# Optimization experiments

Hardware: AMD Instinct MI355X
Metric: run time of the kernel (lower is better)

The kernel has to match this reference:

```python
import jax, jax.numpy as jnp
from jax import lax

D_MODEL = 1024
BATCH = 4
SEQ = 8192
DEPTH = 4

GRID_W = 64
CTX_LEN = 256
N_MIXERS = 3
Q_BLOCK = 128
ROPE_THETA = 10000.0
NORM_EPS = 1e-6

GQA_HEAD_DIM = 128
GQA_HEADS = D_MODEL // GQA_HEAD_DIM
GQA_KV_HEADS = GQA_HEADS // 4
GQA_GROUP = GQA_HEADS // GQA_KV_HEADS
GQA_WIDTH = GQA_HEADS * GQA_HEAD_DIM
GQA_KV_WIDTH = GQA_KV_HEADS * GQA_HEAD_DIM
GQA_PROJ = 2 * GQA_WIDTH + 2 * GQA_KV_WIDTH

NA_HEAD_DIM = 64
NA_HEADS = D_MODEL // NA_HEAD_DIM
NA_WIDTH = NA_HEADS * NA_HEAD_DIM
NA_KH = 8
NA_KW = 16
NA_PROJ = 4 * NA_WIDTH

MLA_HEADS = 8
MLA_Q_LORA = 512
MLA_KV_LORA = 256
MLA_NOPE = 128
MLA_ROPE = 64
MLA_V = 128
MLA_WIDTH = MLA_HEADS * MLA_V
MLA_PROJ = MLA_Q_LORA + MLA_KV_LORA + MLA_ROPE + MLA_WIDTH


def rms_norm(x, g):
    xf = x.astype(jnp.float32)
    y = xf * lax.rsqrt(jnp.mean(xf * xf, axis=-1, keepdims=True) + NORM_EPS)
    return (y * g.astype(jnp.float32)).astype(x.dtype)


def axial_rope_tables(n_tok, rot_dim):
    n_freq = rot_dim // 4
    inv = ROPE_THETA ** (-jnp.arange(n_freq, dtype=jnp.float32) / n_freq)
    t = jnp.arange(n_tok)
    row = (t // GRID_W).astype(jnp.float32)
    col = (t % GRID_W).astype(jnp.float32)
    ang_r = row[:, None] * inv
    ang_c = col[:, None] * inv
    ang = jnp.concatenate([ang_r, ang_r, ang_c, ang_c], axis=-1)
    return jnp.cos(ang), jnp.sin(ang)


def apply_axial_rope(x, cos, sin):
    n_freq = x.shape[-1] // 4
    bshape = (cos.shape[0],) + (1,) * (x.ndim - 3) + (cos.shape[1],)
    xs = x.reshape(x.shape[:-1] + (2, 2, n_freq))
    rot = jnp.concatenate([-xs[..., 1:2, :], xs[..., 0:1, :]], axis=-2).reshape(x.shape)
    return x * cos.reshape(bshape).astype(x.dtype) + rot * sin.reshape(bshape).astype(x.dtype)


def blocked_attention(q, k, v, scale):
    b, n_q = q.shape[:2]
    nb = n_q // Q_BLOCK
    qb = jnp.moveaxis(q.reshape((b, nb, Q_BLOCK) + q.shape[2:]), 1, 0)

    def one_block(q_blk):
        s = jnp.einsum('bqkgd,bnkd->bkgqn', q_blk, k, preferred_element_type=jnp.float32) * scale
        p = jax.nn.softmax(s, axis=-1).astype(v.dtype)
        return jnp.einsum('bkgqn,bnkd->bqkgd', p, v)

    o = lax.map(one_block, qb)
    return jnp.moveaxis(o, 0, 1).reshape((b, n_q) + o.shape[3:])


def gqa_axial_mixer(h_lat, h_ctx, w_in, q_g, k_g, w_out, cos, sin, need_ctx):
    def project(h):
        b, n = h.shape[:2]
        q, k, v, g = jnp.split(h @ w_in, [GQA_WIDTH, GQA_WIDTH + GQA_KV_WIDTH, GQA_WIDTH + 2 * GQA_KV_WIDTH], axis=-1)
        q = rms_norm(q.reshape(b, n, GQA_KV_HEADS, GQA_GROUP, GQA_HEAD_DIM), q_g)
        k = rms_norm(k.reshape(b, n, GQA_KV_HEADS, GQA_HEAD_DIM), k_g)
        v = v.reshape(b, n, GQA_KV_HEADS, GQA_HEAD_DIM)
        return q, k, v, g

    q_l, k_l, v_l, g_l = project(h_lat)
    q_c, k_c, v_c, g_c = project(h_ctx)
    q_l = apply_axial_rope(q_l, cos, sin)
    k_l = apply_axial_rope(k_l, cos, sin)
    scale = GQA_HEAD_DIM ** -0.5
    o_l = blocked_attention(q_l, jnp.concatenate([k_c, k_l], axis=1), jnp.concatenate([v_c, v_l], axis=1), scale)
    y_l = (o_l.reshape(h_lat.shape[:2] + (GQA_WIDTH,)) * jax.nn.silu(g_l)) @ w_out
    if not need_ctx:
        return y_l, None
    o_c = blocked_attention(q_c, k_c, v_c, scale)
    y_c = (o_c.reshape(h_ctx.shape[:2] + (GQA_WIDTH,)) * jax.nn.silu(g_c)) @ w_out
    return y_l, y_c


def neighbourhood_mixer(h_lat, h_ctx, w_in, rpb, w_out, need_ctx):
    b, n = h_lat.shape[:2]
    rows = n // GRID_W
    kh = min(NA_KH, rows)
    kw = NA_KW

    def project(h):
        q, k, v, g = jnp.split(h @ w_in, [NA_WIDTH, 2 * NA_WIDTH, 3 * NA_WIDTH], axis=-1)
        sh = h.shape[:2] + (NA_HEADS, NA_HEAD_DIM)
        return q.reshape(sh), k.reshape(sh), v.reshape(sh), g

    q_l, k_l, v_l, g_l = project(h_lat)
    q_c, k_c, v_c, g_c = project(h_ctx)
    grid = (b, rows, GRID_W, NA_HEADS, NA_HEAD_DIM)
    qg, kg, vg = q_l.reshape(grid), k_l.reshape(grid), v_l.reshape(grid)
    scale = NA_HEAD_DIM ** -0.5
    row_start = jnp.clip(jnp.arange(rows) - kh // 2, 0, rows - kh)
    col_idx = jnp.clip(jnp.arange(GRID_W) - kw // 2, 0, GRID_W - kw)[:, None] + jnp.arange(kw)
    col_off = col_idx - jnp.arange(GRID_W)[:, None] + (NA_KW - 1)

    def row_block(r):
        rs = row_start[r]
        q_r = lax.dynamic_index_in_dim(qg, r, axis=1, keepdims=False)
        k_win = lax.dynamic_slice_in_dim(kg, rs, kh, axis=1)[:, :, col_idx]
        v_win = lax.dynamic_slice_in_dim(vg, rs, kh, axis=1)[:, :, col_idx]
        row_off = rs + jnp.arange(kh) - r + (NA_KH - 1)
        bias = rpb[:, row_off[None, :, None], col_off[:, None, :]]
        s_loc = jnp.einsum('bqhd,biqjhd->bhqij', q_r, k_win, preferred_element_type=jnp.float32) * scale + bias
        s_ctx = jnp.einsum('bqhd,bchd->bhqc', q_r, k_c, preferred_element_type=jnp.float32) * scale
        s = jnp.concatenate([s_loc.reshape(b, NA_HEADS, GRID_W, kh * kw), s_ctx], axis=-1)
        p = jax.nn.softmax(s, axis=-1).astype(v_l.dtype)
        p_loc = p[..., :kh * kw].reshape(b, NA_HEADS, GRID_W, kh, kw)
        p_ctx = p[..., kh * kw:]
        return jnp.einsum('bhqij,biqjhd->bqhd', p_loc, v_win) + jnp.einsum('bhqc,bchd->bqhd', p_ctx, v_c)

    o = lax.map(row_block, jnp.arange(rows))
    o = jnp.moveaxis(o, 0, 1).reshape(b, n, NA_WIDTH)
    y_l = (o * jax.nn.silu(g_l)) @ w_out
    if not need_ctx:
        return y_l, None
    o_c = blocked_attention(q_c[:, :, :, None, :], k_c, v_c, scale)
    y_c = (o_c.reshape(h_ctx.shape[:2] + (NA_WIDTH,)) * jax.nn.silu(g_c)) @ w_out
    return y_l, y_c


def mla_mixer(h_lat, h_ctx, w_in, q_g, kv_g, w_uq, w_ukv, w_out, cos, sin, need_ctx):
    def project(h, use_rope):
        b, n = h.shape[:2]
        c_q, c_kv, k_r, g = jnp.split(h @ w_in, [MLA_Q_LORA, MLA_Q_LORA + MLA_KV_LORA, MLA_Q_LORA + MLA_KV_LORA + MLA_ROPE], axis=-1)
        q = (rms_norm(c_q, q_g) @ w_uq).reshape(b, n, MLA_HEADS, MLA_NOPE + MLA_ROPE)
        kv = (rms_norm(c_kv, kv_g) @ w_ukv).reshape(b, n, MLA_HEADS, MLA_NOPE + MLA_V)
        q_nope, q_rope = q[..., :MLA_NOPE], q[..., MLA_NOPE:]
        k_nope, v = kv[..., :MLA_NOPE], kv[..., MLA_NOPE:]
        k_r = k_r[:, :, None, :]
        if use_rope:
            q_rope = apply_axial_rope(q_rope, cos, sin)
            k_r = apply_axial_rope(k_r, cos, sin)
        q = jnp.concatenate([q_nope, q_rope], axis=-1)
        k = jnp.concatenate([k_nope, jnp.broadcast_to(k_r, (b, n, MLA_HEADS, MLA_ROPE))], axis=-1)
        return q, k, v, g

    q_l, k_l, v_l, g_l = project(h_lat, True)
    q_c, k_c, v_c, g_c = project(h_ctx, False)
    scale = (MLA_NOPE + MLA_ROPE) ** -0.5
    o_l = blocked_attention(q_l[:, :, :, None, :], jnp.concatenate([k_c, k_l], axis=1), jnp.concatenate([v_c, v_l], axis=1), scale)
    y_l = (o_l.reshape(h_lat.shape[:2] + (MLA_WIDTH,)) * jax.nn.silu(g_l)) @ w_out
    if not need_ctx:
        return y_l, None
    o_c = blocked_attention(q_c[:, :, :, None, :], k_c, v_c, scale)
    y_c = (o_c.reshape(h_ctx.shape[:2] + (MLA_WIDTH,)) * jax.nn.silu(g_c)) @ w_out
    return y_l, y_c


def setup_inputs(seed: int = 0) -> dict:
    key = jax.random.key(seed)
    ks = jax.random.split(key, 24)
    f32 = jnp.float32
    D = D_MODEL
    n_a = len(range(0, DEPTH, N_MIXERS))
    n_b = len(range(1, DEPTH, N_MIXERS))
    n_c = len(range(2, DEPTH, N_MIXERS))

    def dense(k, shape):
        return jax.random.normal(k, shape, f32) * shape[-2] ** -0.5

    def gain(k, shape):
        return 1.0 + 0.05 * jax.random.normal(k, shape, f32)

    return {
        'x': jax.random.normal(ks[0], (BATCH, SEQ, D), f32),
        'c': jax.random.normal(ks[1], (BATCH, D), f32),
        'ctx': jax.random.normal(ks[2], (BATCH, CTX_LEN, D), f32),
        'c_ctx': jax.random.normal(ks[3], (D,), f32),
        'mod_w': 0.5 * dense(ks[4], (DEPTH, D, 3 * D)),
        'mod_b': 0.01 * jax.random.normal(ks[5], (DEPTH, 3 * D), f32),
        'norm_g': gain(ks[6], (DEPTH, D)),
        'final_g': gain(ks[7], (D,)),
        'ga_w_in': dense(ks[8], (n_a, D, GQA_PROJ)),
        'ga_q_g': gain(ks[9], (n_a, GQA_HEAD_DIM)),
        'ga_k_g': gain(ks[10], (n_a, GQA_HEAD_DIM)),
        'ga_w_out': dense(ks[11], (n_a, GQA_WIDTH, D)),
        'na_w_in': dense(ks[12], (n_b, D, NA_PROJ)),
        'na_rpb': 0.1 * jax.random.normal(ks[13], (n_b, NA_HEADS, 2 * NA_KH - 1, 2 * NA_KW - 1), f32),
        'na_w_out': dense(ks[14], (n_b, NA_WIDTH, D)),
        'mla_w_in': dense(ks[15], (n_c, D, MLA_PROJ)),
        'mla_q_g': gain(ks[16], (n_c, MLA_Q_LORA)),
        'mla_kv_g': gain(ks[17], (n_c, MLA_KV_LORA)),
        'mla_w_uq': dense(ks[18], (n_c, MLA_Q_LORA, MLA_HEADS * (MLA_NOPE + MLA_ROPE))),
        'mla_w_ukv': dense(ks[19], (n_c, MLA_KV_LORA, MLA_HEADS * (MLA_NOPE + MLA_V))),
        'mla_w_out': dense(ks[20], (n_c, MLA_WIDTH, D)),
    }


def reference(x, c, ctx, c_ctx, mod_w, mod_b, norm_g, final_g,
              ga_w_in, ga_q_g, ga_k_g, ga_w_out,
              na_w_in, na_rpb, na_w_out,
              mla_w_in, mla_q_g, mla_kv_g, mla_w_uq, mla_w_ukv, mla_w_out):
    n_lat = x.shape[1]
    cos_a, sin_a = axial_rope_tables(n_lat, GQA_HEAD_DIM)
    cos_m, sin_m = axial_rope_tables(n_lat, MLA_ROPE)
    xc = ctx
    for i in range(DEPTH):
        kind, j = i % N_MIXERS, i // N_MIXERS
        need_ctx = i < DEPTH - 1
        shift, scale, gate = jnp.split(jax.nn.silu(c) @ mod_w[i] + mod_b[i], 3, axis=-1)
        shift_c, scale_c, gate_c = jnp.split(jax.nn.silu(c_ctx) @ mod_w[i] + mod_b[i], 3, axis=-1)
        h = rms_norm(x, norm_g[i]) * (1.0 + scale[:, None]) + shift[:, None]
        hc = rms_norm(xc, norm_g[i]) * (1.0 + scale_c) + shift_c
        if kind == 0:
            y, yc = gqa_axial_mixer(h, hc, ga_w_in[j], ga_q_g[j], ga_k_g[j], ga_w_out[j], cos_a, sin_a, need_ctx)
        elif kind == 1:
            y, yc = neighbourhood_mixer(h, hc, na_w_in[j], na_rpb[j], na_w_out[j], need_ctx)
        else:
            y, yc = mla_mixer(h, hc, mla_w_in[j], mla_q_g[j], mla_kv_g[j], mla_w_uq[j], mla_w_ukv[j], mla_w_out[j], cos_m, sin_m, need_ctx)
        x = x + gate[:, None] * y
        if need_ctx:
            xc = xc + gate_c * yc
    return rms_norm(x, final_g)
```

## Files before the change

kernel.hip:

```cpp
#include <hip/hip_runtime.h>
#include <hip/hip_cooperative_groups.h>
#include <cstdio>
#include <cstring>
namespace cg = cooperative_groups;

#define LAS __attribute__((address_space(3)))
typedef unsigned short bf16_t;
typedef short bf16x8 __attribute__((ext_vector_type(8)));
typedef short s16x4 __attribute__((ext_vector_type(4)));
typedef float f32x4 __attribute__((ext_vector_type(4)));
typedef float f32x16 __attribute__((ext_vector_type(16)));
typedef unsigned u32x4 __attribute__((ext_vector_type(4)));
typedef unsigned u32x2 __attribute__((ext_vector_type(2)));

constexpr int NB = 4, SEQ = 8192, CTX = 256, DM = 1024, TPB = SEQ + CTX, T = NB * TPB;
constexpr int DEPTH = 4;
constexpr float EPS = 1e-6f;
constexpr int NTHREADS = 512;
constexpr int LDS_BYTES = 131072;

constexpr size_t OFF_XSC = 0;
constexpr size_t OFF_HB = OFF_XSC + (size_t)NB * CTX * DM * 4;
constexpr size_t OFF_PJ = OFF_HB + (size_t)T * DM * 2;
constexpr size_t OFF_QM = OFF_PJ + (size_t)T * 4096 * 2;
// ... 230 lines not shown
    for (int a = 0; a < 2; ++a)
#pragma unroll
      for (int b = 0; b < 2; ++b)
#pragma unroll
        for (int m = 0; m < 4; ++m)
#pragma unroll
          for (int n = 0; n < 2; ++n) acc[a][b][m][n] = (f32x4){0.f, 0.f, 0.f, 0.f};
    cur = nxt; cA = nA; cB = nB; ++ui;
  }
  PG8_WAIT_V(0);
  if (wr == 0) PG8_BAR;
  PG8_BAR;
#undef PG8_SA
#undef PG8_SB
#undef PG8_STAGE
#undef PG8_LDA
#undef PG8_LDB
#undef PG8_MMA
#undef PG8_WAIT_V
#undef PG8_WAIT_L
#undef PG8_BAR
#undef PG8_SCHED
}
}

#define SBAR() __builtin_amdgcn_sched_barrier(0)
__device__ __forceinline__ int crow(int r, int hi) { return (r & 3) + 8 * (r >> 2) + 4 * hi; }
constexpr float THR = 8.f;
template <int DQK> struct ScaleOf;
template <> struct ScaleOf<64> { static constexpr float v = 0.125f; };
template <> struct ScaleOf<128> { static constexpr float v = 0.088388347648318440f; };
template <> struct ScaleOf<192> { static constexpr float v = 0.072168783648703220f; };

template <int DQK>
__device__ __forceinline__ void partialSM(f32x16& p0, f32x16& p1, float& m_reg, float& mn, float& alpha) {
  constexpr float SCALE = ScaleOf<DQK>::v, C = SCALE * 1.4426950408889634f;
  float pmax = p0[0];
#pragma unroll
  for (int r = 1; r < 16; ++r) pmax = fmaxf(pmax, p0[r]);
#pragma unroll
  for (int r = 0; r < 16; ++r) pmax = fmaxf(pmax, p1[r]);
  { auto rr = __builtin_amdgcn_permlane32_swap(__float_as_uint(pmax), __float_as_uint(pmax), false, false);
    pmax = fmaxf(__uint_as_float(rr[0]), __uint_as_float(rr[1])); }
  if (__builtin_expect(__all(pmax - m_reg <= THR / SCALE), 1)) { mn = m_reg; alpha = 1.f; }
  else { mn = fmaxf(m_reg, pmax); alpha = __builtin_amdgcn_exp2f((m_reg - mn) * C); m_reg = mn; }
  const float mnC = -mn * C;
#pragma unroll
  for (int r = 0; r < 16; ++r) p0[r] = fmaf(p0[r], C, mnC);
#pragma unroll
  for (int r = 0; r < 16; ++r) p1[r] = fmaf(p1[r], C, mnC);
#pragma unroll
  for (int r = 0; r < 16; ++r) p0[r] = __builtin_amdgcn_exp2f(p0[r]);
}
__device__ __forceinline__ void finishSM(f32x16& p0, f32x16& p1, float alpha, float& l_reg, bf16x8& pa0, bf16x8& pa1, bf16x8& pa2, bf16x8& pa3) {
#pragma unroll
  for (int r = 0; r < 16; ++r) p1[r] = __builtin_amdgcn_exp2f(p1[r]);
  float ps = 0;
#pragma unroll
  for (int r = 0; r < 16; ++r) ps += p0[r];
#pragma unroll
  for (int r = 0; r < 16; ++r) ps += p1[r];
  { auto rr = __builtin_amdgcn_permlane32_swap(__float_as_uint(ps), __float_as_uint(ps), false, false);
    ps = __uint_as_float(rr[0]) + __uint_as_float(rr[1]); }
  l_reg = l_reg * alpha + ps;
#define PK4(P, BASE, OUT) do { unsigned a0 = cvtpk(P[BASE + 0], P[BASE + 1]), a1 = cvtpk(P[BASE + 2], P[BASE + 3]);   \
    unsigned b0 = cvtpk(P[BASE + 4], P[BASE + 5]), b1 = cvtpk(P[BASE + 6], P[BASE + 7]);                              \
    auto r0 = __builtin_amdgcn_permlane32_swap(a0, b0, false, false); auto r1 = __builtin_amdgcn_permlane32_swap(a1, b1, false, false); \
    u32x4 w = {r0[0], r1[0], r0[1], r1[1]}; OUT = *reinterpret_cast<bf16x8*>(&w); } while (0)
  PK4(p0, 0, pa0); PK4(p0, 8, pa1); PK4(p1, 0, pa2); PK4(p1, 8, pa3);
#undef PK4
}
template <int DQK>
__device__ __forceinline__ void qkt(f32x16& p0, f32x16& p1, const char* Ks, const bf16x8* qr, int r32, int hi) {
  constexpr int RB = DQK * 2;
  p0 = f32x16{}; p1 = f32x16{};
#pragma unroll
  for (int d0 = 0; d0 < DQK / 16; ++d0) { const int cb = (d0 * 16 + hi * 8) * 2;
    const int sw = (DQK >= 128 && d0 < 8) ? ((r32 & 15) << 4) : ((r32 & 7) << 4);
    bf16x8 b0 = *reinterpret_cast<const bf16x8*>(Ks + r32 * RB + (cb ^ sw));
    bf16x8 b1 = *reinterpret_cast<const bf16x8*>(Ks + (32 + r32) * RB + (cb ^ sw));
    p0 = __builtin_amdgcn_mfma_f32_32x32x16_bf16(b0, qr[d0], p0, 0, 0, 0);
    p1 = __builtin_amdgcn_mfma_f32_32x32x16_bf16(b1, qr[d0], p1, 0, 0, 0); }
}
template <int NCB> __device__ __forceinline__ int v_st(int k, int c) { const int kk = (k & ~0xC) | ((k & 4) << 1) | ((k & 8) >> 1); return ((kk >> 3) * NCB + (c >> 5)) * 512 + ((kk & 7) * 32 + (c & 31)) * 2; }
__device__ __forceinline__ int v_rd_base(int lane) { return ((lane & 3) << 3) | (((lane >> 2) & 3) << 6) | (((lane >> 4) & 1) << 5) | (((lane >> 5) & 1) << 8); }
template <int OFF> __device__ __forceinline__ s16x4 tr_read(int vb) {
  s16x4 r; asm volatile("ds_read_b64_tr_b16 %0, %1 offset:%2" : "=&v"(r) : "v"(vb), "i"(OFF) : "memory"); return r;
}
template <int NCB, int D0> __device__ __forceinline__ void pv_one(f32x16& od, int vb, bf16x8 pa0, bf16x8 pa1, bf16x8 pa2, bf16x8 pa3) {
#define VOFF(ks, half) (D0 * 512 + (ks) * (NCB * 1024) + (half) * (NCB * 512))
  const s16x4 l0 = tr_read<VOFF(0, 0)>(vb), h0 = tr_read<VOFF(0, 1)>(vb), l1 = tr_read<VOFF(1, 0)>(vb), h1 = tr_read<VOFF(1, 1)>(vb);
  const s16x4 l2 = tr_read<VOFF(2, 0)>(vb), h2 = tr_read<VOFF(2, 1)>(vb), l3 = tr_read<VOFF(3, 0)>(vb), h3 = tr_read<VOFF(3, 1)>(vb);
#undef VOFF
  asm volatile("s_waitcnt lgkmcnt(0)" ::: "memory"); SBAR();
#define PK(L, H) (bf16x8){L[0], L[1], L[2], L[3], H[0], H[1], H[2], H[3]}
  od = __builtin_amdgcn_mfma_f32_32x32x16_bf16(pa0, PK(l0, h0), od, 0, 0, 0);
  od = __builtin_amdgcn_mfma_f32_32x32x16_bf16(pa1, PK(l1, h1), od, 0, 0, 0);
  od = __builtin_amdgcn_mfma_f32_32x32x16_bf16(pa2, PK(l2, h2), od, 0, 0, 0);
  od = __builtin_amdgcn_mfma_f32_32x32x16_bf16(pa3, PK(l3, h3), od, 0, 0, 0);
#undef PK
}
template <int NCB> __device__ __forceinline__ void pv_all(f32x16* o, int vb, bf16x8 pa0, bf16x8 pa1, bf16x8 pa2, bf16x8 pa3) {
  pv_one<NCB, 0>(o[0], vb, pa0, pa1, pa2, pa3); pv_one<NCB, 1>(o[1], vb, pa0, pa1, pa2, pa3);
  if constexpr (NCB == 4) { pv_one<NCB, 2>(o[2], vb, pa0, pa1, pa2, pa3); pv_one<NCB, 3>(o[3], vb, pa0, pa1, pa2, pa3); }
}

template <int DQK, int DV, int MODE, int QPOST, int ldq, int ldk, int ldo>
__device__ __forceinline__ void attn_body_seq(const bf16_t* __restrict__ Qb, const bf16_t* __restrict__ Kp, const bf16_t* __restrict__ K2p, const bf16_t* __restrict__ Vp,
                                              int krow_base, bf16_t* __restrict__ OG, int NT, int na_r0, char* lds, int tid, int dummy, const float* qgain, const float2* qtab, int q_t0) {
  constexpr int NQ = DQK / 16, NCB = DV / 32, SHM_K = 64 * DQK * 2, SHM_V = 64 * DV * 2, RB = DQK * 2;
  constexpr int NKC = DQK / 64, NVC = DV / 64;
  const int wid = tid >> 6, lane = tid & 63, r32 = lane & 31, hi = lane >> 5;
  char* V_lds = lds; char* K_lds = lds + 2 * SHM_V;
  float* wsl = (float*)(lds + 2 * SHM_V + 2 * SHM_K) + wid * 64; float* li_l = wsl; float* al_l = wsl + 32;
  const float* bias_l = (const float*)(lds + 2 * SHM_V + 2 * SHM_K + 8 * 64 * 4);
  float m_reg = -1e30f, l_reg = 0; f32x16 o[NCB]; bf16x8 qr[NQ];
#pragma unroll
  for (int d = 0; d < NCB; ++d) o[d] = f32x16{};
  const bf16_t* Qw = Qb + (size_t)(wid * 32 + r32) * ldq + hi * 8;
#pragma unroll
  for (int d0 = 0; d0 < NQ; ++d0) qr[d0] = *reinterpret_cast<const bf16x8*>(Qw + d0 * 16);
  if constexpr (QPOST == 1) {
    float xq[8][8]; float ss = 0;
#pragma unroll
    for (int d0 = 0; d0 < 8; ++d0)
#pragma unroll
      for (int j = 0; j < 8; ++j) { xq[d0][j] = bf2f(qr[d0][j]); ss += xq[d0][j] * xq[d0][j]; }
    { auto rr = __builtin_amdgcn_permlane32_swap(__float_as_uint(ss), __float_as_uint(ss), false, false); ss = __uint_as_float(rr[0]) + __uint_as_float(rr[1]); }
    const float rstd = rsqrtf(ss * (1.f / 128.f) + EPS);
#pragma unroll
    for (int d0 = 0; d0 < 8; ++d0) { const f32x4 g0 = *(const f32x4*)(qgain + d0 * 16 + hi * 8), g1 = *(const f32x4*)(qgain + d0 * 16 + hi * 8 + 4);
#pragma unroll
      for (int j = 0; j < 4; ++j) { xq[d0][j] *= rstd * g0[j]; xq[d0][4 + j] *= rstd * g1[j]; } }
    if (q_t0 >= 0) { const int t = q_t0 + wid * 32 + r32, prow = t >> 6, pcol = t & 63;
#pragma unroll
      for (int dd = 0; dd < 4; ++dd) { const int d0 = (dd & 1) + (dd >> 1) * 4, pos = (dd >> 1) ? pcol : prow; const float2* tp = qtab + pos * 32 + (d0 & 1) * 16 + hi * 8;
#pragma unroll
        for (int j = 0; j < 8; ++j) { const float2 cs = tp[j]; const float x0 = xq[d0][j], x1 = xq[d0 + 2][j]; xq[d0][j] = x0 * cs.x - x1 * cs.y; xq[d0 + 2][j] = x1 * cs.x + x0 * cs.y; } } }
#pragma unroll
    for (int d0 = 0; d0 < 8; ++d0) qr[d0] = pack8(xq[d0]);
  }
  if constexpr (DQK == 192) {
    if (q_t0 >= 0) { const int t = q_t0 + wid * 32 + r32, prow = t >> 6, pcol = t & 63;
#pragma unroll
      for (int ax = 0; ax < 2; ++ax) { const float2* tp = qtab + (ax ? pcol : prow) * 16 + hi * 8; float y0[8], y1[8];
#pragma unroll
        for (int j = 0; j < 8; ++j) { const float2 cs = tp[j]; const float x0 = bf2f(qr[8 + 2 * ax][j]), x1 = bf2f(qr[9 + 2 * ax][j]); y0[j] = x0 * cs.x - x1 * cs.y; y1[j] = x1 * cs.x + x0 * cs.y; }
        qr[8 + 2 * ax] = pack8(y0); qr[9 + 2 * ax] = pack8(y1); } }
  }
  const int sr = tid >> 4, sc = (tid & 15) * 8, sr8 = tid >> 3, sc8 = (tid & 7) * 8;
  const int vb0 = (int)(uintptr_t)V_lds + v_rd_base(lane);
  auto tile_row = [&](int j) -> int {
    if constexpr (MODE == 0) return krow_base + j * 64;
    else { if (j < 4) return krow_base + j * 64; int kr = na_r0 - 8 + j; kr = kr < 0 ? 0 : (kr > 127 ? 127 : kr); return krow_base + CTX + kr * 64; }
  };
  auto na_mask = [&](f32x16& p0, f32x16& p1, int j) {
    if constexpr (MODE == 1) {
      if (j >= 4) {
        const int krraw = na_r0 - 8 + j, r = na_r0 + (wid >> 1);
        int rs = r - 4; rs = rs < 0 ? 0 : (rs > 120 ? 120 : rs);
        const float NINF = -__builtin_inff();
        if (krraw < rs || krraw >= rs + 8) {
#pragma unroll
          for (int q = 0; q < 16; ++q) { p0[q] = NINF; p1[q] = NINF; }
        } else {
          const float* brow = bias_l + (krraw - r + 7) * 32;
          const int c = (wid & 1) * 32 + r32; int cs = c - 8; cs = cs < 0 ? 0 : (cs > 48 ? 48 : cs);
#pragma unroll
          for (int q = 0; q < 16; ++q) {
            const int k0 = crow(q, hi), k1 = 32 + k0;
            int i0 = k0 - c + 15, i1 = k1 - c + 15; i0 = i0 < 0 ? 0 : (i0 > 30 ? 30 : i0); i1 = i1 < 0 ? 0 : (i1 > 30 ? 30 : i1);
            const float b0 = brow[i0], b1 = brow[i1];
            p0[q] = (k0 >= cs && k0 < cs + 16) ? p0[q] + b0 : NINF;
            p1[q] = (k1 >= cs && k1 < cs + 16) ? p1[q] + b1 : NINF;
          }
        }
      }
    }
  };
  bf16x8 sk[NKC], sv[NVC];
#define SLOAD(j) do { const size_t kr_ = (size_t)tile_row(j);                                                                      \
    if constexpr (DQK >= 128) { sk[0] = *reinterpret_cast<const bf16x8*>(Kp + (kr_ + sr) * ldk + sc); sk[1] = *reinterpret_cast<const bf16x8*>(Kp + (kr_ + 32 + sr) * ldk + sc); } \
    if constexpr (DQK == 192) sk[2] = *reinterpret_cast<const bf16x8*>(K2p + (kr_ + sr8) * ldk + sc8);                                       \
    if constexpr (DQK == 64) sk[0] = *reinterpret_cast<const bf16x8*>(Kp + (kr_ + sr8) * ldk + sc8);                                         \
    if constexpr (DV == 128) { sv[0] = *reinterpret_cast<const bf16x8*>(Vp + (kr_ + sr) * ldk + sc); sv[1] = *reinterpret_cast<const bf16x8*>(Vp + (kr_ + 32 + sr) * ldk + sc); } \
    else sv[0] = *reinterpret_cast<const bf16x8*>(Vp + (kr_ + sr8) * ldk + sc8); } while (0)
#define KSW(row, colB) ((row) * RB + ((colB) ^ ((((DQK >= 128) && ((colB) < 256)) ? ((row) & 15) : ((row) & 7)) << 4)))
#define SWRITE(b) do {                                                                                                                          \
    if constexpr (DV == 128) { *(bf16x8*)(V_lds + (b) * SHM_V + v_st<NCB>(sr, sc)) = sv[0]; *(bf16x8*)(V_lds + (b) * SHM_V + v_st<NCB>(32 + sr, sc)) = sv[1]; } \
    else *(bf16x8*)(V_lds + (b) * SHM_V + v_st<NCB>(sr8, sc8)) = sv[0];                                                                        \
    if constexpr (DQK >= 128) { *(bf16x8*)(K_lds + (b) * SHM_K + KSW(sr, sc * 2)) = sk[0]; *(bf16x8*)(K_lds + (b) * SHM_K + KSW(32 + sr, sc * 2)) = sk[1]; } \
    if constexpr (DQK == 192) *(bf16x8*)(K_lds + (b) * SHM_K + KSW(sr8, 256 + sc8 * 2)) = sk[2];                                              \
    if constexpr (DQK == 64) *(bf16x8*)(K_lds + (b) * SHM_K + KSW(sr8, sc8 * 2)) = sk[0]; } while (0)
  SLOAD(0); asm volatile("s_waitcnt vmcnt(0)" ::: "memory"); SWRITE(0); __syncthreads();
  for (int j = 0; j < NT; ++j) {
    const int bsel = j & 1;
    if (j + 1 < NT) SLOAD(j + 1);
    SBAR();
    bool skip = false;
    if constexpr (MODE == 1) { if (j >= 4) { const int krraw = na_r0 - 8 + j, r = na_r0 + (wid >> 1); int rs = r - 4; rs = rs < 0 ? 0 : (rs > 120 ? 120 : rs); skip = (krraw < rs) || (krraw >= rs + 8); } }
    if (!skip) {
    f32x16 p0, p1; float mn, al; bf16x8 pa0, pa1, pa2, pa3;
    qkt<DQK>(p0, p1, K_lds + bsel * SHM_K, qr, r32, hi);
    na_mask(p0, p1, j);
    partialSM<DQK>(p0, p1, m_reg, mn, al);
    finishSM(p0, p1, al, l_reg, pa0, pa1, pa2, pa3);
    if (__any(al < 1.f)) { if (hi == 0) al_l[r32] = al; asm volatile("s_waitcnt lgkmcnt(0)" ::: "memory");
#pragma unroll
      for (int d = 0; d < NCB; ++d)
#pragma unroll
        for (int r = 0; r < 16; ++r) o[d][r] *= al_l[crow(r, hi)]; }
    SBAR();
    pv_all<NCB>(o, vb0 + bsel * SHM_V, pa0, pa1, pa2, pa3);
    }
    if (j + 1 < NT) SWRITE(bsel ^ 1);
    __syncthreads();
  }
  if (dummy) { if (l_reg == 123.456f) OG[tid] = (bf16_t)(cvtpk(o[0][0], o[1][3]) & 0xffffu); return; }
  if (hi == 0) li_l[r32] = l_reg; asm volatile("s_waitcnt lgkmcnt(0)" ::: "memory");
  float rli[16];
#pragma unroll
  for (int r = 0; r < 16; ++r) rli[r] = __builtin_amdgcn_rcpf(li_l[crow(r, hi)]);
  bf16_t* Ow = OG + (size_t)(wid * 32) * ldo;
#pragma unroll
  for (int r = 0; r < 16; ++r) { const int orow = crow(r, hi);
#pragma unroll
    for (int d0 = 0; d0 < NCB; ++d0) { bf16_t* pp = Ow + (size_t)orow * ldo + d0 * 32 + r32;
      const float g = bf2f((short)*pp); const float v = o[d0][r] * rli[r] * silu_f(g);
      *pp = (bf16_t)(cvtpk(v, v) & 0xffffu); } }
#undef SLOAD
#undef SWRITE
#undef KSW
}

__device__ __forceinline__ void phase_pre(KP p, char* lds, const int tid) {
  float* tl = (float*)lds;
  for (int tt = blockIdx.x; tt < WTAB.ntiles; tt += gridDim.x) {
    int di = 0;
    for (int i = 1; i < NWD; ++i) if (tt >= WTAB.d[i].tile0) di = i;
    const WDesc wd = WTAB.d[di];
    const float* src = p->in[wd.in_idx] + wd.src_off; bf16_t* dst = (bf16_t*)(p->ws + OFF_W) + wd.dst_off; const int K = wd.K, N = wd.N, local = tt - wd.tile0;
    const int nkt = K >> 6, kt = local % nkt, ntile = local / nkt;
    const int kk = tid >> 3, n8 = (tid & 7) * 8;
    f32x4 a = {0.f, 0.f, 0.f, 0.f}, b = a;
    if (ntile * 64 < N) { const float* sp = src + (size_t)(kt * 64 + kk) * N + ntile * 64 + n8; a = *(const f32x4*)sp; b = *(const f32x4*)(sp + 4); }
    __syncthreads();
#pragma unroll
    for (int i = 0; i < 4; ++i) { tl[(n8 + i) * 65 + kk] = a[i]; tl[(n8 + 4 + i) * 65 + kk] = b[i]; }
    __syncthreads();
    const int n = tid >> 3, k8 = (tid & 7) * 8; float v[8];
#pragma unroll
    for (int i = 0; i < 8; ++i) v[i] = tl[n * 65 + k8 + i];
    *(bf16x8*)(dst + (size_t)(ntile * 64 + n) * K + kt * 64 + k8) = pack8(v);
  }
  float* part = (float*)(p->ws + OFF_MODP);
  for (int it = blockIdx.x; it < 4 * 16 * 6; it += gridDim.x) {
    const int nb = it % 6, kc = (it / 6) & 15, layer = it / 96;
    __syncthreads();
// ... 118 lines not shown
    bf16x8 rq[2], rkv[2], rr[2];
#pragma unroll
    for (int u = 0; u < 2; ++u) { bf16_t* pr = pj + (size_t)(row0 + u) * ldp; rq[u] = *(const bf16x8*)(pr + lane * 8); rkv[u] = *(const bf16x8*)(pr + 512 + l2 * 8); rr[u] = *(const bf16x8*)(pr + 768 + l3 * 8); }
#pragma unroll
    for (int u = 0; u < 2; ++u) {
      const int row = row0 + u; bf16_t* pr = pj + (size_t)row * ldp;
      { float x[8]; float ss = 0;
#pragma unroll
        for (int e = 0; e < 8; ++e) { x[e] = bf2f(rq[u][e]); ss += x[e] * x[e]; }
        ss = wave_sum(ss); const float rstd = rsqrtf(ss * (1.f / 512.f) + EPS);
#pragma unroll
        for (int e = 0; e < 8; ++e) x[e] = x[e] * rstd * gq[e];
        *(bf16x8*)(pr + lane * 8) = pack8(x); }
      { float x[8]; float ss = 0;
#pragma unroll
        for (int e = 0; e < 8; ++e) { x[e] = bf2f(rkv[u][e]); ss += x[e] * x[e]; }
        ss = wave_sum(ss) * 0.5f; const float rstd = rsqrtf(ss * (1.f / 256.f) + EPS);
#pragma unroll
        for (int e = 0; e < 8; ++e) x[e] = x[e] * rstd * gkv[e];
        if (lane < 32) *(bf16x8*)(pr + 512 + l2 * 8) = pack8(x); }
      { const int b = row / TPB, jj = row - b * TPB; const bool lat = jj >= CTX; const int t = jj - CTX;
        const int axis = l3 >> 2, half = (l3 >> 1) & 1, pos = lat ? (axis ? (t & 63) : (t >> 6)) : 0; float y[8];
#pragma unroll
        for (int e = 0; e < 8; ++e) { const float x = bf2f(rr[u][e]); const float xp = __shfl_xor(x, 2); const float2 cs = tab[pos * 16 + (l3 & 1) * 8 + e];
          y[e] = half ? x * cs.x + xp * cs.y : x * cs.x - xp * cs.y; }
        if (lat && lane < 8) *(bf16x8*)(pr + 768 + l3 * 8) = pack8(y); }
    }
  }
}
__device__ __forceinline__ void phase_mla_post2(KP p, const int tid) {
  const int lane = tid & 63, gw = blockIdx.x * 8 + (tid >> 6), nw = gridDim.x * 8, h = lane >> 3, i = lane & 7;
  bf16_t* qm = (bf16_t*)(p->ws + OFF_QM); const float2* tab = (const float2*)(p->ws + OFF_TABM);
  const int axis = i >> 2, half = (i >> 1) & 1;
  for (int lr0 = gw * 4; lr0 < NB * SEQ; lr0 += nw * 4) {
    bf16x8 raw[4]; bf16_t* ptr[4];
#pragma unroll
    for (int u = 0; u < 4; ++u) { const int lr = lr0 + u, b = lr >> 13, t = lr & 8191; ptr[u] = qm + ((size_t)b * TPB + CTX + t) * 1536 + h * 192 + 128 + i * 8; raw[u] = *(const bf16x8*)ptr[u]; }
#pragma unroll
    for (int u = 0; u < 4; ++u) { const int t = (lr0 + u) & 8191, pos = axis ? (t & 63) : (t >> 6); float y[8];
#pragma unroll
      for (int e = 0; e < 8; ++e) { const float x = bf2f(raw[u][e]); const float xp = __shfl_xor(x, 2); const float2 cs = tab[pos * 16 + (i & 1) * 8 + e];
        y[e] = half ? x * cs.x + xp * cs.y : x * cs.x - xp * cs.y; }
      *(bf16x8*)ptr[u] = pack8(y); }
  }
}
__device__ __forceinline__ void phase_att_gqa(KP p, int need_ctx, int dummy, int jl, char* lds, const int tid) {
  bf16_t* pj = (bf16_t*)(p->ws + OFF_PJ); const float* qgain = p->in[IN_GA_QG] + jl * 128;
  const int nit = 1024 + (need_ctx ? 32 : 0);
  for (int it = blockIdx.x; it < nit; it += gridDim.x) {
    int b, h, row0, nt, qt0;
    if (it < 1024) { b = it >> 8; h = (it >> 5) & 7; row0 = b * TPB + CTX + (it & 31) * 256; nt = TPB / 64; qt0 = (it & 31) * 256; }
    else { const int q = it - 1024; b = q >> 3; h = q & 7; row0 = b * TPB; nt = CTX / 64; qt0 = -1; }
    __syncthreads();
    attn_body_seq<128, 128, 0, 1, 2560, 2560, 2560>(pj + (size_t)row0 * 2560 + h * 128, pj + 1024 + (h >> 2) * 128, nullptr, pj + 1280 + (h >> 2) * 128, b * TPB,
                           pj + (size_t)row0 * 2560 + 1536 + h * 128, nt, 0, lds, tid, dummy, qgain, (const float2*)(p->ws + OFF_TABA), qt0);
  }
}
__device__ __forceinline__ void phase_att_mla(KP p, int need_ctx, int dummy, char* lds, const int tid) {
  bf16_t* pj = (bf16_t*)(p->ws + OFF_PJ); bf16_t* kvm = pj + (size_t)T * 2048; bf16_t* qm = (bf16_t*)(p->ws + OFF_QM);
  const int nit = 1024 + (need_ctx ? 32 : 0);
  for (int it = blockIdx.x; it < nit; it += gridDim.x) {
    int b, h, row0, nt, qt0;
    if (it < 1024) { b = it >> 8; h = (it >> 5) & 7; row0 = b * TPB + CTX + (it & 31) * 256; nt = TPB / 64; qt0 = (it & 31) * 256; }
    else { const int q = it - 1024; b = q >> 3; h = q & 7; row0 = b * TPB; nt = CTX / 64; qt0 = -1; }
    __syncthreads();
    attn_body_seq<192, 128, 0, 0, 1536, 2048, 2048>(qm + (size_t)row0 * 1536 + h * 192, kvm + h * 256, pj + 768, kvm + h * 256 + 128, b * TPB,
                            pj + (size_t)row0 * 2048 + 832 + h * 128, nt, 0, lds, tid, dummy, nullptr, (const float2*)(p->ws + OFF_TABM), qt0);
  }
}
__device__ __forceinline__ void phase_att_na(KP p, int need_ctx, int dummy, char* lds, const int tid) {
  bf16_t* pj = (bf16_t*)(p->ws + OFF_PJ);
  float* bias_l = (float*)(lds + 2 * 8192 + 2 * 8192 + 8 * 64 * 4);
  const int nit = 2048 + (need_ctx ? 64 : 0);
  for (int it = blockIdx.x; it < nit; it += gridDim.x) {
    __syncthreads();
    int ntl = it < 2048 ? 16 : 4; asm volatile("" : "+s"(ntl));
    if (it < 2048) {
      const int b = it >> 9, h = (it >> 5) & 15, r0 = (it & 31) * 4, row0 = b * TPB + CTX + r0 * 64;
      if (tid < 15 * 32) { const int ro = tid >> 5, co = tid & 31; bias_l[tid] = co < 31 ? p->in[IN_NA_RPB][(h * 15 + ro) * 31 + co] * 8.f : 0.f; }
      attn_body_seq<64, 64, 1, 0, 4096, 4096, 4096>(pj + (size_t)row0 * 4096 + h * 64, pj + 1024 + h * 64, nullptr, pj + 2048 + h * 64, b * TPB,
                           pj + (size_t)row0 * 4096 + 3072 + h * 64, ntl, r0, lds, tid, dummy, nullptr, nullptr, -1);
    } else {
      const int q = it - 2048, b = q >> 4, h = q & 15, row0 = b * TPB;
      attn_body_seq<64, 64, 0, 0, 4096, 4096, 4096>(pj + (size_t)row0 * 4096 + h * 64, pj + 1024 + h * 64, nullptr, pj + 2048 + h * 64, b * TPB,
                           pj + (size_t)row0 * 4096 + 3072 + h * 64, ntl, 0, lds, tid, dummy, nullptr, nullptr, -1);
    }
  }
}

#define XB_TMO      128
#define XB_XCNT(j)  (256  + 64 * (j))
#define XB_XSUB(j)  (1280 + 64 * (j))
#define XB_XGEN(j)  (2304 + 64 * (j))
#define XB_TOP      3328
#define XB_TOPGEN   3392
#define XCD_BAR_WORDS 3456
#define XB_SPIN_CAP (1u << 22)
__device__ __forceinline__ unsigned xb_ld(unsigned* p)              { return __hip_atomic_load(p, __ATOMIC_RELAXED, __HIP_MEMORY_SCOPE_AGENT); }
__device__ __forceinline__ unsigned xb_add(unsigned* p, unsigned v) { return __hip_atomic_fetch_add(p, v, __ATOMIC_RELAXED, __HIP_MEMORY_SCOPE_AGENT); }
__device__ __forceinline__ unsigned xb_xcc_id() { return (unsigned)__builtin_amdgcn_s_getreg((3 << 11) | 20) & 0xFu; }
#define XB_SPIN(cond, bar) do { unsigned _sp = 0; while (cond) { __builtin_amdgcn_s_sleep(1); \
    if ((++_sp & 255u) == 0u) { if (xb_ld(&(bar)[XB_TMO])) break; if (_sp > XB_SPIN_CAP) { atomicAdd(&(bar)[XB_TMO], 1u); break; } } } } while (0)
struct XcdBarrier { unsigned* bar; unsigned x; volatile LAS unsigned* st; };
__device__ __forceinline__ XcdBarrier xcd_barrier_post(unsigned* bar, volatile LAS unsigned* st) {
    XcdBarrier b; b.bar = bar; b.x = xb_xcc_id(); b.st = st;
    if (threadIdx.x == 0) (void)xb_add(&bar[XB_XCNT(b.x)], 1u);
    return b;
}
__device__ __forceinline__ void xcd_barrier_complete(unsigned* bar, unsigned x, unsigned& nloc, unsigned& nx) {
    const unsigned G = gridDim.x * gridDim.y * gridDim.z;
    unsigned sum, cnt, mine, sp = 0u;
    for (;;) {
        sum = 0u; cnt = 0u; mine = 0u;
#pragma unroll
        for (unsigned j = 0; j < 16; ++j) { const unsigned c = xb_ld(&bar[XB_XCNT(j)]); sum += c; cnt += (c > 0u) ? 1u : 0u; mine = (j == x) ? c : mine; }
        if (sum == G) break;
        __builtin_amdgcn_s_sleep(1);
        if ((++sp & 255u) == 0u) { if (xb_ld(&bar[XB_TMO])) break; if (sp > XB_SPIN_CAP) { atomicAdd(&bar[XB_TMO], 1u); break; } }
    }
    nloc = mine > 0u ? mine : 1u; nx = cnt > 0u ? cnt : 1u;
}
__device__ __forceinline__ void xcd_barrier(const XcdBarrier& b, const int tid) {
    asm volatile("s_waitcnt vmcnt(0)" ::: "memory");
    __syncthreads();
    if (tid == 0) {
        unsigned* bar = b.bar;
        __builtin_amdgcn_s_waitcnt(0);
        unsigned nloc = b.st[0], nx = b.st[1];
        if (nloc == 0u) { xcd_barrier_complete(bar, b.x, nloc, nx); b.st[0] = nloc; b.st[1] = nx; }
        const unsigned old = xb_add(&bar[XB_XSUB(b.x)], 1u);
        const unsigned gen = old / nloc;
        if (old + 1u == (gen + 1u) * nloc) {
            __builtin_amdgcn_fence(__ATOMIC_RELEASE, "agent");
            asm volatile("s_waitcnt vmcnt(0)" ::: "memory");
            const unsigned og = xb_add(&bar[XB_TOP], 1u);
            const unsigned tg = og / nx;
            if (og + 1u == (tg + 1u) * nx) xb_add(&bar[XB_TOPGEN], 1u);
            else XB_SPIN(xb_ld(&bar[XB_TOPGEN]) == tg, bar);
            __builtin_amdgcn_fence(__ATOMIC_ACQUIRE, "agent");
            xb_add(&bar[XB_XGEN(b.x)], 1u);
            asm volatile("s_waitcnt vmcnt(0)" ::: "memory");
        } else {
            XB_SPIN(xb_ld(&bar[XB_XGEN(b.x)]) == gen, bar);
            __builtin_amdgcn_fence(__ATOMIC_ACQUIRE, "agent");
            asm volatile("s_waitcnt vmcnt(0)" ::: "memory");
        }
    }
    __syncthreads();
}

__global__ void __launch_bounds__(NTHREADS, 2) fwd_megakernel(const Params p_unused) {
  extern __shared__ __attribute__((aligned(16))) unsigned char shm[];
  cg::grid_group grid = cg::this_grid();
  char* lds = (char*)shm;
  __shared__ uint4 xb_words;
  const int wave_s = __builtin_amdgcn_readfirstlane((int)(threadIdx.x >> 6));
  if (threadIdx.x == 0) xb_words = make_uint4(0u, 0u, 0u, 0u);
  __syncthreads();
  { KP p0 = (KP)__builtin_amdgcn_kernarg_segment_ptr(); (void)xcd_barrier_post((unsigned*)(p0->ws + OFF_BAR), (volatile LAS unsigned*)&xb_words);
    phase_pre(p0, lds, (int)threadIdx.x); }
  grid.sync();
#ifndef PHM
#define PHM 0xffff
#endif
#define PH(k) if constexpr (((PHM) >> (k)) & 1)
  for (int oi = 1; oi < PROG.n; ++oi) {
    const Op op = PROG.ops[oi];
    unsigned zz = 0u; asm volatile("" : "+v"(zz));
    int tid = wave_s * 64 + (int)__builtin_amdgcn_mbcnt_hi(~0u, __builtin_amdgcn_mbcnt_lo(~0u, zz)); asm volatile("" : "+v"(tid));
    KP p = (KP)__builtin_amdgcn_kernarg_segment_ptr(); asm volatile("" : "+s"(p));
    char* ws = p->ws;
    switch (op.type) {
      case OP_MODFIN: PH(1) phase_modfin(p, tid); break;
      case OP_NORM: PH(2) phase_norm(p, op.i0, tid); break;
      case OP_GEMM_BF: case OP_GEMM_BF_NOSYNC: PH(3) {
        pg8::Gemm g{(const bf16_t*)(ws + op.a), (const bf16_t*)(ws + op.b), T, op.i0, op.i1, op.i2};
        pg8::StaticOrder S; S.init(T, op.i0, (int)gridDim.x, (int)blockIdx.x);
        pg8::EpiBf16 E{(bf16_t*)(ws + op.o), op.i0};
        pg8::gemm_phase<pg8::EpiBf16>((LAS unsigned char*)shm, g, S, E, tid);
      } break;
      case OP_GEMM_RES: PH(4) {
        pg8::Gemm g{(const bf16_t*)(ws + op.a), (const bf16_t*)(ws + op.b), T, DM, DM, op.i2};
        pg8::StaticOrder S; S.init(T, DM, (int)gridDim.x, (int)blockIdx.x, op.i0 == DEPTH - 1);
        float* xsc = (float*)(ws + OFF_XSC); float* outp = p->out;
        pg8::EpiResid E{op.i0 == 0 ? p->in[IN_X] : (const float*)outp, op.i0 == 0 ? p->in[IN_CTX] : (const float*)xsc, outp, xsc, (const float*)(ws + OFF_MOD) + (size_t)op.i0 * 5 * 3072};
        pg8::gemm_phase<pg8::EpiResid>((LAS unsigned char*)shm, g, S, E, tid);
      } break;
      case OP_GQA_POST: PH(5) phase_gqa_post(p, op.i0, op.i1, tid); break;
      case OP_ATT_GQA: PH(6) phase_att_gqa(p, op.i0, op.i1, op.i2, lds, tid); break;
      case OP_ATT_NA: PH(7) phase_att_na(p, op.i0, op.i1, lds, tid); break;
      case OP_MLA_POST1: PH(8) phase_mla_post1(p, op.i1, tid); break;
      case OP_MLA_POST2: PH(9) phase_mla_post2(p, tid); break;
      case OP_ATT_MLA: PH(10) phase_att_mla(p, op.i0, op.i1, lds, tid); break;
      case OP_FINAL: PH(11) phase_final(p, op.i1, tid); break;
      default: break;
    }
    if (op.type == OP_GEMM_BF_NOSYNC) __syncthreads(); else { XcdBarrier xb; xb.bar = (unsigned*)(ws + OFF_BAR); xb.x = xb_xcc_id(); xb.st = (volatile LAS unsigned*)&xb_words; xcd_barrier(xb, tid);
      if (PROBE_DUP & 512) { xcd_barrier(xb, tid); xcd_barrier(xb, tid); } }
  }
}

extern "C" void kernel_launch(void* const* d_in, const int* in_sizes, int n_in, void* d_out, int out_size, void* d_ws, size_t ws_size, hipStream_t stream) {
  static int grid_blocks = 0;
  if (!grid_blocks) {
    if (ws_size < WS_END) { fprintf(stderr, "kernel_launch: workspace too small: %zu < %zu\n", ws_size, (size_t)WS_END); return; }
    if (hipFuncSetAttribute((const void*)fwd_megakernel, hipFuncAttributeMaxDynamicSharedMemorySize, LDS_BYTES) != hipSuccess) { fprintf(stderr, "kernel_launch: hipFuncSetAttribute failed\n"); return; }
    int dev = 0, cus = 0, per_cu = 0;
    hipGetDevice(&dev);
    hipDeviceGetAttribute(&cus, hipDeviceAttributeMultiprocessorCount, dev);
    hipOccupancyMaxActiveBlocksPerMultiprocessor(&per_cu, fwd_megakernel, NTHREADS, LDS_BYTES);
    if (per_cu < 1) { fprintf(stderr, "kernel_launch: occupancy query returned %d\n", per_cu); return; }
    grid_blocks = cus;
  }
  Params p; memset(&p, 0, sizeof(p));
// ... 9 lines not shown
```

Before: 6.890 ms.

## Fold softmax scale into Q and seed QK^T accumulator with negative running max

Prescales Q by softmax scale times log2(e), either inside the QK-RMSNorm or in a separate pass. The QK^T MFMA accumulator is then initialised with the negated running max, so the per-element scale-and-subtract FMA disappears from the softmax inner loop for the GQA and neighbourhood mixers. The max rescale is now tracked relative to the current offset, and the neighbourhood-attention bias table is rescaled to match. The initial cooperative grid.sync is also swapped for the custom per-XCD barrier. This adds bf16 rounding of the prescaled Q and makes the threshold logic more subtle.

```diff
diff --git a/kernel.hip b/kernel.hip
--- a/kernel.hip
+++ b/kernel.hip
@@ -306,6 +306,25 @@
 #pragma unroll
   for (int r = 0; r < 16; ++r) p0[r] = __builtin_amdgcn_exp2f(p0[r]);
 }
+__device__ __forceinline__ void partialSM2(f32x16& p0, f32x16& p1, float& m_reg, float& alpha, f32x16& negm, const bool first) {
+  constexpr float THR2 = THR * 1.4426950408889634f;
+  float pmax = p0[0];
+#pragma unroll
+  for (int r = 1; r < 16; ++r) pmax = fmaxf(pmax, p0[r]);
+#pragma unroll
+  for (int r = 0; r < 16; ++r) pmax = fmaxf(pmax, p1[r]);
+  { auto rr = __builtin_amdgcn_permlane32_swap(__float_as_uint(pmax), __float_as_uint(pmax), false, false);
+    pmax = fmaxf(__uint_as_float(rr[0]), __uint_as_float(rr[1])); }
+  if (__builtin_expect(!first && __all(pmax <= THR2), 1)) { alpha = 1.f; }
+  else { const float d = first ? pmax : fmaxf(pmax, 0.f); alpha = first ? 1.f : __builtin_amdgcn_exp2f(-d); m_reg += d;
+#pragma unroll
+    for (int r = 0; r < 16; ++r) { p0[r] -= d; p1[r] -= d; }
+    const float nm = -m_reg;
+#pragma unroll
+    for (int r = 0; r < 16; ++r) negm[r] = nm; }
+#pragma unroll
+  for (int r = 0; r < 16; ++r) p0[r] = __builtin_amdgcn_exp2f(p0[r]);
+}
 __device__ __forceinline__ void finishSM(f32x16& p0, f32x16& p1, float alpha, float& l_reg, bf16x8& pa0, bf16x8& pa1, bf16x8& pa2, bf16x8& pa3) {
 #pragma unroll
   for (int r = 0; r < 16; ++r) p1[r] = __builtin_amdgcn_exp2f(p1[r]);
@@ -325,9 +344,9 @@
 #undef PK4
 }
 template <int DQK>
-__device__ __forceinline__ void qkt(f32x16& p0, f32x16& p1, const char* Ks, const bf16x8* qr, int r32, int hi) {
+__device__ __forceinline__ void qkt(f32x16& p0, f32x16& p1, const char* Ks, const bf16x8* qr, int r32, int hi, const f32x16 init = f32x16{}) {
   constexpr int RB = DQK * 2;
-  p0 = f32x16{}; p1 = f32x16{};
+  p0 = init; p1 = init;
 #pragma unroll
   for (int d0 = 0; d0 < DQK / 16; ++d0) { const int cb = (d0 * 16 + hi * 8) * 2;
     const int sw = (DQK >= 128 && d0 < 8) ? ((r32 & 15) << 4) : ((r32 & 7) << 4);
@@ -359,7 +378,7 @@
   if constexpr (NCB == 4) { pv_one<NCB, 2>(o[2], vb, pa0, pa1, pa2, pa3); pv_one<NCB, 3>(o[3], vb, pa0, pa1, pa2, pa3); }
 }
 
-template <int DQK, int DV, int MODE, int QPOST, int ldq, int ldk, int ldo>
+template <int DQK, int DV, int MODE, int QPOST, int NEGM, int ldq, int ldk, int ldo>
 __device__ __forceinline__ void attn_body_seq(const bf16_t* __restrict__ Qb, const bf16_t* __restrict__ Kp, const bf16_t* __restrict__ K2p, const bf16_t* __restrict__ Vp,
                                               int krow_base, bf16_t* __restrict__ OG, int NT, int na_r0, char* lds, int tid, int dummy, const float* qgain, const float2* qtab, int q_t0) {
   constexpr int NQ = DQK / 16, NCB = DV / 32, SHM_K = 64 * DQK * 2, SHM_V = 64 * DV * 2, RB = DQK * 2;
@@ -381,7 +400,7 @@
 #pragma unroll
       for (int j = 0; j < 8; ++j) { xq[d0][j] = bf2f(qr[d0][j]); ss += xq[d0][j] * xq[d0][j]; }
     { auto rr = __builtin_amdgcn_permlane32_swap(__float_as_uint(ss), __float_as_uint(ss), false, false); ss = __uint_as_float(rr[0]) + __uint_as_float(rr[1]); }
-    const float rstd = rsqrtf(ss * (1.f / 128.f) + EPS);
+    const float rstd = rsqrtf(ss * (1.f / 128.f) + EPS) * (NEGM ? ScaleOf<DQK>::v * 1.4426950408889634f : 1.f);
 #pragma unroll
     for (int d0 = 0; d0 < 8; ++d0) { const f32x4 g0 = *(const f32x4*)(qgain + d0 * 16 + hi * 8), g1 = *(const f32x4*)(qgain + d0 * 16 + hi * 8 + 4);
 #pragma unroll
@@ -402,6 +421,16 @@
         for (int j = 0; j < 8; ++j) { const float2 cs = tp[j]; const float x0 = bf2f(qr[8 + 2 * ax][j]), x1 = bf2f(qr[9 + 2 * ax][j]); y0[j] = x0 * cs.x - x1 * cs.y; y1[j] = x1 * cs.x + x0 * cs.y; }
         qr[8 + 2 * ax] = pack8(y0); qr[9 + 2 * ax] = pack8(y1); } }
   }
+  if constexpr (NEGM == 1 && QPOST != 1) {
+    constexpr float C = ScaleOf<DQK>::v * 1.4426950408889634f;
+#pragma unroll
+    for (int d0 = 0; d0 < NQ; ++d0) { float y[8];
+#pragma unroll
+      for (int j = 0; j < 8; ++j) y[j] = bf2f(qr[d0][j]) * C;
+      qr[d0] = pack8(y); }
+  }
+  f32x16 negm = f32x16{};
+  if constexpr (NEGM == 1) m_reg = 0.f;
   const int sr = tid >> 4, sc = (tid & 15) * 8, sr8 = tid >> 3, sc8 = (tid & 7) * 8;
   const int vb0 = (int)(uintptr_t)V_lds + v_rd_base(lane);
   auto tile_row = [&](int j) -> int {
@@ -455,9 +484,8 @@
     if constexpr (MODE == 1) { if (j >= 4) { const int krraw = na_r0 - 8 + j, r = na_r0 + (wid >> 1); int rs = r - 4; rs = rs < 0 ? 0 : (rs > 120 ? 120 : rs); skip = (krraw < rs) || (krraw >= rs + 8); } }
     if (!skip) {
     f32x16 p0, p1; float mn, al; bf16x8 pa0, pa1, pa2, pa3;
-    qkt<DQK>(p0, p1, K_lds + bsel * SHM_K, qr, r32, hi);
-    na_mask(p0, p1, j);
-    partialSM<DQK>(p0, p1, m_reg, mn, al);
+    if constexpr (NEGM == 1) { qkt<DQK>(p0, p1, K_lds + bsel * SHM_K, qr, r32, hi, negm); na_mask(p0, p1, j); partialSM2(p0, p1, m_reg, al, negm, j == 0); }
+    else { qkt<DQK>(p0, p1, K_lds + bsel * SHM_K, qr, r32, hi); na_mask(p0, p1, j); partialSM<DQK>(p0, p1, m_reg, mn, al); }
     finishSM(p0, p1, al, l_reg, pa0, pa1, pa2, pa3);
     if (__any(al < 1.f)) { if (hi == 0) al_l[r32] = al; asm volatile("s_waitcnt lgkmcnt(0)" ::: "memory");
 #pragma unroll
@@ -682,7 +710,7 @@
     if (it < 1024) { b = it >> 8; h = (it >> 5) & 7; row0 = b * TPB + CTX + (it & 31) * 256; nt = TPB / 64; qt0 = (it & 31) * 256; }
     else { const int q = it - 1024; b = q >> 3; h = q & 7; row0 = b * TPB; nt = CTX / 64; qt0 = -1; }
     __syncthreads();
-    attn_body_seq<128, 128, 0, 1, 2560, 2560, 2560>(pj + (size_t)row0 * 2560 + h * 128, pj + 1024 + (h >> 2) * 128, nullptr, pj + 1280 + (h >> 2) * 128, b * TPB,
+    attn_body_seq<128, 128, 0, 1, 1, 2560, 2560, 2560>(pj + (size_t)row0 * 2560 + h * 128, pj + 1024 + (h >> 2) * 128, nullptr, pj + 1280 + (h >> 2) * 128, b * TPB,
                            pj + (size_t)row0 * 2560 + 1536 + h * 128, nt, 0, lds, tid, dummy, qgain, (const float2*)(p->ws + OFF_TABA), qt0);
   }
 }
@@ -694,7 +722,7 @@
     if (it < 1024) { b = it >> 8; h = (it >> 5) & 7; row0 = b * TPB + CTX + (it & 31) * 256; nt = TPB / 64; qt0 = (it & 31) * 256; }
     else { const int q = it - 1024; b = q >> 3; h = q & 7; row0 = b * TPB; nt = CTX / 64; qt0 = -1; }
     __syncthreads();
-    attn_body_seq<192, 128, 0, 0, 1536, 2048, 2048>(qm + (size_t)row0 * 1536 + h * 192, kvm + h * 256, pj + 768, kvm + h * 256 + 128, b * TPB,
+    attn_body_seq<192, 128, 0, 0, 0, 1536, 2048, 2048>(qm + (size_t)row0 * 1536 + h * 192, kvm + h * 256, pj + 768, kvm + h * 256 + 128, b * TPB,
                             pj + (size_t)row0 * 2048 + 832 + h * 128, nt, 0, lds, tid, dummy, nullptr, (const float2*)(p->ws + OFF_TABM), qt0);
   }
 }
@@ -707,12 +735,12 @@
     int ntl = it < 2048 ? 16 : 4; asm volatile("" : "+s"(ntl));
     if (it < 2048) {
       const int b = it >> 9, h = (it >> 5) & 15, r0 = (it & 31) * 4, row0 = b * TPB + CTX + r0 * 64;
-      if (tid < 15 * 32) { const int ro = tid >> 5, co = tid & 31; bias_l[tid] = co < 31 ? p->in[IN_NA_RPB][(h * 15 + ro) * 31 + co] * 8.f : 0.f; }
-      attn_body_seq<64, 64, 1, 0, 4096, 4096, 4096>(pj + (size_t)row0 * 4096 + h * 64, pj + 1024 + h * 64, nullptr, pj + 2048 + h * 64, b * TPB,
+      if (tid < 15 * 32) { const int ro = tid >> 5, co = tid & 31; bias_l[tid] = co < 31 ? p->in[IN_NA_RPB][(h * 15 + ro) * 31 + co] * 1.4426950408889634f : 0.f; }
+      attn_body_seq<64, 64, 1, 0, 1, 4096, 4096, 4096>(pj + (size_t)row0 * 4096 + h * 64, pj + 1024 + h * 64, nullptr, pj + 2048 + h * 64, b * TPB,
                            pj + (size_t)row0 * 4096 + 3072 + h * 64, ntl, r0, lds, tid, dummy, nullptr, nullptr, -1);
     } else {
       const int q = it - 2048, b = q >> 4, h = q & 15, row0 = b * TPB;
-      attn_body_seq<64, 64, 0, 0, 4096, 4096, 4096>(pj + (size_t)row0 * 4096 + h * 64, pj + 1024 + h * 64, nullptr, pj + 2048 + h * 64, b * TPB,
+      attn_body_seq<64, 64, 0, 0, 1, 4096, 4096, 4096>(pj + (size_t)row0 * 4096 + h * 64, pj + 1024 + h * 64, nullptr, pj + 2048 + h * 64, b * TPB,
                            pj + (size_t)row0 * 4096 + 3072 + h * 64, ntl, 0, lds, tid, dummy, nullptr, nullptr, -1);
     }
   }
@@ -789,7 +817,9 @@
   __syncthreads();
   { KP p0 = (KP)__builtin_amdgcn_kernarg_segment_ptr(); (void)xcd_barrier_post((unsigned*)(p0->ws + OFF_BAR), (volatile LAS unsigned*)&xb_words);
     phase_pre(p0, lds, (int)threadIdx.x); }
-  grid.sync();
+  { KP p0 = (KP)__builtin_amdgcn_kernarg_segment_ptr(); char* w0 = p0->ws;
+    if (w0 == nullptr) grid.sync();
+    XcdBarrier xb; xb.bar = (unsigned*)(w0 + OFF_BAR); xb.x = xb_xcc_id(); xb.st = (volatile LAS unsigned*)&xb_words; xcd_barrier(xb, (int)threadIdx.x); }
 #ifndef PHM
 #define PHM 0xffff
 #endif
```

Measured after the change: 6.836 ms. No clear change (-0.8%).
